# Kernel tuning notes

Hardware: AMD Instinct MI355X
Metric: run time of the kernel (lower is better)

Reference implementation:

```python
import math
import jax, jax.numpy as jnp
from jax import lax


D_MODEL = 2048
BATCH = 4
SEQ = 8192
DEPTH = 2
DEC_BATCH = 1
DEC_SEQ = 16384

N_EVEN = (DEPTH + 1) // 2
N_ODD = DEPTH // 2
EPS = 1e-6
A_WIDTH = D_MODEL // 2
A_HEAD = 64
A_HEADS = A_WIDTH // A_HEAD
A_DECAY_LORA = 64
A_ICL_LORA = 64
A_GATE_LORA = 128
A_COLS = 3 * A_WIDTH + 2 * A_DECAY_LORA + 2 * A_ICL_LORA + A_GATE_LORA
A_SPLITS = (A_WIDTH, 2 * A_WIDTH, 3 * A_WIDTH, 3 * A_WIDTH + 2 * A_DECAY_LORA, 3 * A_WIDTH + 2 * A_DECAY_LORA + 2 * A_ICL_LORA)
RWKV_GN_EPS = 64e-5
DECAY_SCALE = math.exp(-0.5)
B_WIDTH = D_MODEL - A_WIDTH
B_GROUP = 16
B_GROUPS = B_WIDTH // B_GROUP
B_STATE = 64
EVEN_IN = A_COLS + B_WIDTH
C_HEADS = 8
C_NOPE = 64
C_ROPE = 32
C_V = 128
C_Q_RANK = 512
C_KV_RANK = 256
ROPE_THETA = 10000.0
D_HEADS = 8
D_HEAD = 64
D_V = 2 * D_HEAD
SUBLN_EPS = 1e-5
N_BUCKETS = 32
MAX_DISTANCE = 128
ODD_SPLITS = (C_Q_RANK, C_Q_RANK + C_KV_RANK, C_Q_RANK + C_KV_RANK + C_ROPE, C_Q_RANK + C_KV_RANK + C_ROPE + D_HEADS * 2 * D_HEAD, C_Q_RANK + C_KV_RANK + C_ROPE + 2 * D_HEADS * 2 * D_HEAD)
ODD_IN = C_Q_RANK + C_KV_RANK + C_ROPE + 2 * D_HEADS * 2 * D_HEAD + D_HEADS * D_V
Q_BLOCK = 128
FFN_HIDDEN = 5632
N_MOD = 6


def _f32(t):
    return t.astype(jnp.float32)


def rmsnorm(x, g, eps=EPS):
    xf = _f32(x)
    y = xf * lax.rsqrt(jnp.mean(xf * xf, axis=-1, keepdims=True) + eps)
    return (y * _f32(g)).astype(x.dtype)


def centred_shift(x):
    xp = jnp.pad(x, ((0, 0), (1, 1), (0, 0)))
    return 0.5 * (xp[:, :-2] + xp[:, 2:])


def to_blocks(t):
    b, s = t.shape[0], t.shape[1]
    return jnp.moveaxis(t.reshape((b, s // Q_BLOCK, Q_BLOCK) + t.shape[2:]), 1, 0)


def from_blocks(t):
    t = jnp.moveaxis(t, 0, 1)
    return t.reshape((t.shape[0], t.shape[1] * t.shape[2]) + t.shape[3:])


def rwkv7_scan(r, w, k, v, kk, a, reverse):
    bsz, _, h, n = r.shape
    b = a * kk
    xs = tuple(jnp.moveaxis(t, 1, 0) for t in (r, w, k, v, kk, b))

    def step(state, inp):
        r_t, w_t, k_t, v_t, kk_t, b_t = inp
        sa = jnp.einsum('bhvk,bhk->bhv', state, kk_t)
        state = state * w_t[:, :, None, :] - sa[..., None] * b_t[:, :, None, :] + v_t[..., None] * k_t[:, :, None, :]
        return state, jnp.einsum('bhvk,bhk->bhv', state, r_t)

    s0 = jnp.zeros((bsz, h, n, n), jnp.float32)
    _, ys = lax.scan(step, s0, xs, reverse=reverse)
    return jnp.moveaxis(ys, 0, 1)


def rwkv7_mixer(pa, mu, w0, w_up, a0, a_up, g_up, k_k, k_a, r_k, lnx_g, lnx_b):
    bsz, s, _ = pa.shape
    pa = pa + mu * (centred_shift(pa) - pa)
    r, k, v, dw, da, dg = jnp.split(_f32(pa), A_SPLITS, axis=-1)
    dw = dw.reshape(bsz, s, 2, A_DECAY_LORA)
    da = da.reshape(bsz, s, 2, A_ICL_LORA)
    decay = jnp.exp(-DECAY_SCALE * jax.nn.sigmoid(_f32(w0) + jnp.einsum('bsdr,drc->bsdc', jnp.tanh(dw), _f32(w_up))))
    icl = jax.nn.sigmoid(_f32(a0) + jnp.einsum('bsdr,drc->bsdc', da, _f32(a_up)))
    g = jax.nn.sigmoid(dg) @ _f32(g_up)

    def heads(t):
        return t.reshape(bsz, s, A_HEADS, A_HEAD)

    kk = heads(k * _f32(k_k))
    kk = kk / jnp.maximum(jnp.sqrt(jnp.sum(kk * kk, axis=-1, keepdims=True)), 1e-12)
    r_h, v_h = heads(r), heads(v)
    y = jnp.zeros_like(r_h)
    bonus = jnp.zeros(r_h.shape[:-1] + (1,), jnp.float32)
    for d in range(2):
        k_dh = heads(k * (1.0 + (icl[:, :, d] - 1.0) * _f32(k_a)))
        y = y + rwkv7_scan(r_h, heads(decay[:, :, d]), k_dh, v_h, kk, heads(icl[:, :, d]), reverse=(d == 1))
        bonus = bonus + jnp.sum(r_h * k_dh * _f32(r_k), axis=-1, keepdims=True)
    mean = jnp.mean(y, axis=-1, keepdims=True)
    var = jnp.mean(jnp.square(y - mean), axis=-1, keepdims=True)
    y = ((y - mean) * lax.rsqrt(var + RWKV_GN_EPS)).reshape(bsz, s, A_WIDTH) * _f32(lnx_g) + _f32(lnx_b)
    y = y + (bonus * v_h).reshape(bsz, s, A_WIDTH)
    return (y * g).astype(pa.dtype)


def _complex_combine(e1, e2):
    a1r, a1i, b1r, b1i = e1
    a2r, a2i, b2r, b2i = e2
    return (a2r * a1r - a2i * a1i,
            a2r * a1i + a2i * a1r,
            a2r * b1r - a2i * b1i + b2r,
            a2r * b1i + a2i * b1r + b2i)


def s5_mixer(u, lam_re, lam_im, log_step, b_re, b_im, c_re, c_im, d_skip, w_glu, b_glu):
    bsz, s, _ = u.shape
    uf = _f32(u).reshape(bsz, s, B_GROUPS, B_GROUP)
    y = uf * _f32(d_skip).reshape(B_GROUPS, B_GROUP)
    for d in range(2):
        lr, li = _f32(lam_re[d]), _f32(lam_im[d])
        step = jnp.exp(_f32(log_step[d]))[:, None]
        mag = jnp.exp(lr * step)
        ar, ai = mag * jnp.cos(li * step), mag * jnp.sin(li * step)
        den = lr * lr + li * li
        nr, ni = ar - 1.0, ai
        fr, fi = (nr * lr + ni * li) / den, (ni * lr - nr * li) / den
        br, bi = _f32(b_re[d]), _f32(b_im[d])
        bbr = fr[..., None] * br - fi[..., None] * bi
        bbi = fr[..., None] * bi + fi[..., None] * br
        xr = jnp.einsum('bsgc,gpc->bsgp', uf, bbr)
        xi = jnp.einsum('bsgc,gpc->bsgp', uf, bbi)
        a_r = jnp.broadcast_to(ar, (1, s, B_GROUPS, B_STATE))
        a_i = jnp.broadcast_to(ai, (1, s, B_GROUPS, B_STATE))
        _, _, hr, hi = lax.associative_scan(_complex_combine, (a_r, a_i, xr, xi), reverse=(d == 1), axis=1)
        y = y + jnp.einsum('bsgp,gcp->bsgc', hr, _f32(c_re[d])) - jnp.einsum('bsgp,gcp->bsgc', hi, _f32(c_im[d]))
    z = jax.nn.gelu(y.reshape(bsz, s, B_WIDTH))
    z = z * jax.nn.sigmoid(z @ _f32(w_glu) + _f32(b_glu))
    return z.astype(u.dtype)


def rope_tables(s, dim):
    inv = 1.0 / (ROPE_THETA ** (jnp.arange(0, dim, 2, dtype=jnp.float32) / dim))
    ang = jnp.arange(s, dtype=jnp.float32)[:, None] * inv[None, :]
    return jnp.cos(ang), jnp.sin(ang)


def apply_rope(x, cos, sin):
    x1, x2 = jnp.split(_f32(x), 2, axis=-1)
    return jnp.concatenate([x1 * cos - x2 * sin, x1 * sin + x2 * cos], axis=-1).astype(x.dtype)


def mla_mixer(cq, ckv, kr, q_norm_g, kv_norm_g, w_uq, w_ukv):
    bsz, s, _ = cq.shape
    q = (rmsnorm(cq, q_norm_g) @ w_uq).reshape(bsz, s, C_HEADS, C_NOPE + C_ROPE)
    q_nope, q_rope = q[..., :C_NOPE], q[..., C_NOPE:]
    kv = (rmsnorm(ckv, kv_norm_g) @ w_ukv).reshape(bsz, s, C_HEADS, C_NOPE + C_V)
    k_nope, v = kv[..., :C_NOPE], kv[..., C_NOPE:]
    cos, sin = rope_tables(s, C_ROPE)
    q_rope = apply_rope(q_rope, cos[:, None, :], sin[:, None, :])
    k_rope = apply_rope(kr, cos, sin)
    scale = (C_NOPE + C_ROPE) ** -0.5

    def block(args):
        qn, qr = args
        sc = jnp.einsum('bqhd,bkhd->bhqk', qn, k_nope) + jnp.einsum('bqhd,bkd->bhqk', qr, k_rope)
        p = jax.nn.softmax(_f32(sc) * scale, axis=-1)
        return jnp.einsum('bhqk,bkhd->bqhd', p.astype(v.dtype), v)

    out = from_blocks(lax.map(block, (to_blocks(q_nope), to_blocks(q_rope))))
    return out.reshape(bsz, s, C_HEADS * C_V)


def t5_bucket(rel):
    half = N_BUCKETS // 2
    max_exact = half // 2
    n = jnp.abs(rel)
    large = max_exact + (jnp.log(jnp.maximum(n, 1).astype(jnp.float32) / max_exact) / math.log(MAX_DISTANCE / max_exact) * (half - max_exact)).astype(jnp.int32)
    large = jnp.minimum(large, half - 1)
    return jnp.where(rel > 0, half, 0) + jnp.where(n < max_exact, n, large)


def diff_mixer(q, k, v, rel_bias, lq1, lk1, lq2, lk2, subln_g, lambda_init):
    bsz, s = q.shape[0], q.shape[1]
    lam = jnp.exp(jnp.sum(_f32(lq1) * _f32(lk1))) - jnp.exp(jnp.sum(_f32(lq2) * _f32(lk2))) + lambda_init
    scale = D_HEAD ** -0.5
    kpos = jnp.arange(s, dtype=jnp.int32)

    def block(args):
        qb, blk = args
        qpos = blk * Q_BLOCK + jnp.arange(Q_BLOCK, dtype=jnp.int32)
        bias = jnp.moveaxis(_f32(rel_bias)[t5_bucket(kpos[None, :] - qpos[:, None])], -1, 0)
        sc = _f32(jnp.einsum('bqhmd,bkhmd->bhmqk', qb, k)) * scale + bias[None, :, None]
        p = jax.nn.softmax(sc, axis=-1)
        attn = p[:, :, 0] - lam * p[:, :, 1]
        return jnp.einsum('bhqk,bkhd->bqhd', attn.astype(v.dtype), v)

    nb = s // Q_BLOCK
    out = from_blocks(lax.map(block, (to_blocks(q), jnp.arange(nb, dtype=jnp.int32))))
    out = rmsnorm(out, subln_g, SUBLN_EPS) * (1.0 - lambda_init)
    return out.reshape(bsz, s, D_HEADS * D_V)


def conv_ffn(h, w_up, conv_w, conv_b, w_down):
# ... rest of the reference not shown
```

## Files before the change

### kernel.hip

```cpp
#include <hip/hip_runtime.h>
#include <hip/hip_cooperative_groups.h>
#include <cstdio>
#include <cstdint>
namespace cg = cooperative_groups;
typedef _Float16 hf;
using h8 = __attribute__((ext_vector_type(8))) _Float16;
using h4 = __attribute__((ext_vector_type(4))) _Float16;
using f4 = __attribute__((ext_vector_type(4))) float;
using u4 = __attribute__((ext_vector_type(4))) unsigned;

#define T_TOK 49152
#ifndef STOP_AT
#define STOP_AT 100
#endif
#define DI __device__ __forceinline__
constexpr size_t MiB = 1ull << 20;

struct Params {
  const float* in[48];
  float* out;
  char* ws;
  long stop;
};

// ... 14 lines not shown
constexpr size_t SM_BONUS = 5 * MiB;
constexpr size_t W0_IN = 0, W0_OUT = 9175040, W0_GLU = 13369344, W0_GUP = 14417920, W0_FUP = 14548992, W0_FDN = 37617664;
constexpr size_t W1_IN = 0, W1_OUT = 7929856, W1_UQ = 12124160, W1_UKV = 12517376, W1_FUP = 12910592, W1_FDN = 35979264;

DI int tidx() { int t = __builtin_amdgcn_workitem_id_x(); asm volatile("" : "+v"(t)); return t; }
DI float shx(float x, int m) {
  const int xi = __builtin_bit_cast(int, x); int r;
  switch (m) {
    case 1: r = __builtin_amdgcn_ds_swizzle(xi, 0x041f); break;
    case 2: r = __builtin_amdgcn_ds_swizzle(xi, 0x081f); break;
    case 4: r = __builtin_amdgcn_ds_swizzle(xi, 0x101f); break;
    case 8: r = __builtin_amdgcn_ds_swizzle(xi, 0x201f); break;
    case 16: r = __builtin_amdgcn_ds_swizzle(xi, 0x401f); break;
    default: r = __builtin_amdgcn_ds_bpermute(((tidx() & 63) ^ m) << 2, xi); break;
  }
  return __builtin_bit_cast(float, r);
}
DI int seq_of(int t) { return t < 32768 ? (t >> 13) : 4; }
DI int seq_start(int s) { return s < 4 ? s * 8192 : 32768; }
DI int seq_len(int s) { return s < 4 ? 8192 : 16384; }
DI float sigmoidf_(float x) { return 1.f / (1.f + __expf(-x)); }
DI h4 cvt4(f4 v) { h4 r; r[0] = (hf)v[0]; r[1] = (hf)v[1]; r[2] = (hf)v[2]; r[3] = (hf)v[3]; return r; }
DI void sincos_red(float x, float& s, float& c) {
  double a = (double)x; double n = rint(a * 0.15915494309189535); float r = (float)(a - n * 6.283185307179586);
  s = __sinf(r); c = __cosf(r);
}
DI float allred16(float x) {
  x += __builtin_bit_cast(float, __builtin_amdgcn_update_dpp(0, __builtin_bit_cast(int, x), 0x128, 0xf, 0xf, false));
  x += __builtin_bit_cast(float, __builtin_amdgcn_update_dpp(0, __builtin_bit_cast(int, x), 0x124, 0xf, 0xf, false));
  x += __builtin_bit_cast(float, __builtin_amdgcn_update_dpp(0, __builtin_bit_cast(int, x), 0x122, 0xf, 0xf, false));
  x += __builtin_bit_cast(float, __builtin_amdgcn_update_dpp(0, __builtin_bit_cast(int, x), 0x121, 0xf, 0xf, false));
  return x;
}
DI f4 mfma16(h8 a, h8 b, f4 c) { return __builtin_amdgcn_mfma_f32_16x16x32_f16(a, b, c, 0, 0, 0); }

__device__ __forceinline__ void cvt_t(const float* __restrict__ src, hf* __restrict__ dst, int K, int N, char* smem) {
  float* tile = (float*)smem;
  const int tk = K >> 6, tn = N >> 5, total = tk * tn, tid = tidx();
  for (int t = blockIdx.x; t < total; t += gridDim.x) {
    int kt = t / tn, nt = t - kt * tn;
    __syncthreads();
    int n = tid & 31, kr = tid >> 5;
#pragma unroll
    for (int i = 0; i < 8; ++i) tile[(kr + 8 * i) * 33 + n] = src[(size_t)(kt * 64 + kr + 8 * i) * N + nt * 32 + n];
    __syncthreads();
    int on = tid >> 3, ok = (tid & 7) * 8;
    h8 o;
#pragma unroll
    for (int e = 0; e < 8; ++e) o[e] = (hf)tile[(ok + e) * 33 + on];
    *(h8*)(dst + (size_t)(nt * 32 + on) * K + kt * 64 + ok) = o;
  }
}

__device__ __forceinline__ void adaln_phase(const Params& p, char* smem) {
  float* scs = (float*)smem;
  float* red = scs + 5 * 2048;
  float* mod = (float*)(p.ws + OFF_SMALL + SM_MOD);
  const int tid = tidx();
  __syncthreads();
  for (int i = tid; i < 5 * 2048; i += 256) {
    int s = i >> 11, k = i & 2047;
    float c = s < 4 ? p.in[2][s * 2048 + k] : p.in[3][k];
    scs[i] = c / (1.f + __expf(-c));
  }
  __syncthreads();
  for (int item = blockIdx.x; item < 384; item += gridDim.x) {
// ... 176 lines not shown
    float* xr = p.out + (size_t)t * 2048;
    float4 v[8]; float ss = 0.f;
#pragma unroll
    for (int i = 0; i < 8; ++i) { v[i] = ((const float4*)xr)[i * 64 + lane]; ss += v[i].x * v[i].x + v[i].y * v[i].y + v[i].z * v[i].z + v[i].w * v[i].w; }
#pragma unroll
    for (int o = 32; o; o >>= 1) ss += shx(ss, o);
    float r = rsqrtf(ss * (1.f / 2048.f) + 1e-6f);
#pragma unroll
    for (int i = 0; i < 8; ++i) {
      int idx = (i * 64 + lane) * 4;
      float4 g4 = *(const float4*)(p.in[47] + idx);
      float4 o; o.x = v[i].x * r * g4.x; o.y = v[i].y * r * g4.y; o.z = v[i].z * r * g4.z; o.w = v[i].w * r * g4.w;
      *(float4*)(xr + idx) = o;
    }
  }
}

struct GemmArgs { const hf* A; size_t lda, sA; const hf* Bt; size_t ldb, sB; int M, N, K, nb; };

#define EPI_BEGIN _Pragma("unroll") for (int mi = 0; mi < 8; ++mi) _Pragma("unroll") for (int ni = 0; ni < 8; ++ni) { \
    const int row = row0 + mi * 16 + fr; const int c = col0 + ni * 16 + fq * 4; const f4 v = acc[mi][ni]; (void)row; (void)c; (void)b;
#define EPI_END __builtin_amdgcn_sched_barrier(0); }

constexpr int G_LD = 72;
constexpr int G_STAGE = 512 * G_LD;
constexpr int DYN_LDS = 2 * G_STAGE * 2;

template <class Epi>
__device__ __forceinline__ void gemm_run(const GemmArgs g, Epi epi, char* smem) {
  hf* sbase = (hf*)smem;
  const int tid = tidx(), lane = tid & 63, wv = tid >> 6, wm = wv >> 1, wn = wv & 1, fr = lane & 15, fq = lane >> 4;
  const int tm = g.M >> 8, tn = (g.N + 255) >> 8, per = tm * tn, total = per * g.nb, nk = g.K >> 6;
  const int lr = tid >> 3, lc = (tid & 7) * 8;
  for (int tile = blockIdx.x; tile < total; tile += gridDim.x) {
    int gidx = tile;
    if (gridDim.x == 256 && (tile | 255) < total) { const int s = tile & 255; gidx = (tile & ~255) + (s & 7) * 32 + (s >> 3); }
    const int b = gidx / per, r = gidx - b * per;
    const int band = r / (tm * 8), rbn = r - band * tm * 8, bw = min(8, tn - band * 8);
    const int mt = rbn / bw, nt = band * 8 + rbn - mt * bw;
    const hf* Ap = g.A + (size_t)b * g.sA + (size_t)(mt * 256 + lr) * g.lda + lc;
    const hf* Bp = g.Bt + (size_t)b * g.sB + (size_t)(nt * 256 + lr) * g.ldb + lc;
    u4 ra[8], rb[8];
    f4 acc[8][8];
#pragma unroll
    for (int i = 0; i < 8; ++i)
#pragma unroll
      for (int j = 0; j < 8; ++j) acc[i][j] = (f4){0.f, 0.f, 0.f, 0.f};
    __syncthreads();
#pragma unroll
    for (int i = 0; i < 8; ++i) { ra[i] = *(const u4*)(Ap + (size_t)(32 * i) * g.lda); rb[i] = *(const u4*)(Bp + (size_t)(32 * i) * g.ldb); }
#pragma unroll
    for (int i = 0; i < 8; ++i) { *(u4*)(sbase + (lr + 32 * i) * G_LD + lc) = ra[i]; *(u4*)(sbase + (256 + lr + 32 * i) * G_LD + lc) = rb[i]; }
    if (nk > 1) {
#pragma unroll
      for (int i = 0; i < 8; ++i) { ra[i] = *(const u4*)(Ap + (size_t)(32 * i) * g.lda + 64); rb[i] = *(const u4*)(Bp + (size_t)(32 * i) * g.ldb + 64); }
    }
    __syncthreads();
    for (int kt = 0; kt < nk; ++kt) {
      if (kt + 1 < nk) {
        hf* st = sbase + ((kt + 1) & 1) * G_STAGE;
#pragma unroll
        for (int i = 0; i < 8; ++i) { *(u4*)(st + (lr + 32 * i) * G_LD + lc) = ra[i]; *(u4*)(st + (256 + lr + 32 * i) * G_LD + lc) = rb[i]; }
      }
      if (kt + 2 < nk) {
        const int ko = (kt + 2) * 64;
#pragma unroll
        for (int i = 0; i < 8; ++i) { ra[i] = *(const u4*)(Ap + (size_t)(32 * i) * g.lda + ko); rb[i] = *(const u4*)(Bp + (size_t)(32 * i) * g.ldb + ko); }
      }
      __builtin_amdgcn_sched_barrier(0);
      const hf* sA = sbase + (kt & 1) * G_STAGE + (wm * 128 + fr) * G_LD + fq * 8;
      const hf* sB = sbase + (kt & 1) * G_STAGE + (256 + wn * 128 + fr) * G_LD + fq * 8;
#pragma unroll
      for (int ks = 0; ks < 2; ++ks) {
        h8 af[8];
#pragma unroll
        for (int i = 0; i < 8; ++i) af[i] = *(const h8*)(sA + i * 16 * G_LD + ks * 32);
#pragma unroll
        for (int nh = 0; nh < 2; ++nh) {
          h8 bf[4];
#pragma unroll
          for (int i = 0; i < 4; ++i) bf[i] = *(const h8*)(sB + (nh * 4 + i) * 16 * G_LD + ks * 32);
#pragma unroll
          for (int mi = 0; mi < 8; ++mi)
#pragma unroll
            for (int ni = 0; ni < 4; ++ni) acc[mi][nh * 4 + ni] = mfma16(bf[ni], af[mi], acc[mi][nh * 4 + ni]);
          __builtin_amdgcn_sched_barrier(0);
        }
      }
      __syncthreads();
    }
    epi(acc, b, mt * 256 + wm * 128, nt * 256 + wn * 128, fr, fq);
  }
}

struct EpiInproj0 { hf* prw; hf* us5;
  DI void operator()(f4 (&acc)[8][8], int b, int row0, int col0, int fr, int fq) const {
    EPI_BEGIN
      if (c < 3456) *(h4*)(prw + (size_t)row * 3456 + c) = cvt4(v);
      else if (c < 4480) { int cu = c - 3456, g = cu >> 4, cc = cu & 15; *(h4*)(us5 + ((size_t)g * 1536 + (row >> 5)) * 768 + (row & 31) * 16 + cc) = cvt4(v); }
    EPI_END } };
struct EpiS5p1 { float* E;
  DI void operator()(f4 (&acc)[8][8], int b, int row0, int col0, int fr, int fq) const {
    EPI_BEGIN
      *(f4*)(E + ((size_t)b * 1536 + row) * 256 + c) = v;
    EPI_END } };
struct EpiS5p2 { hf* z16;
  DI void operator()(f4 (&acc)[8][8], int b, int row0, int col0, int fr, int fq) const {
    EPI_BEGIN
      int tok = row * 32 + (c >> 4), cc = c & 15; h4 o;
#pragma unroll
      for (int j = 0; j < 4; ++j) { float y = v[j] * (1.f / 256.f); float u = 0.7978845608f * (y + 0.044715f * y * y * y); float th = 1.f - 2.f / (1.f + __expf(2.f * u)); o[j] = (hf)(0.5f * y * (1.f + th)); }
      *(h4*)(z16 + (size_t)tok * 1024 + b * 16 + cc) = o;
    EPI_END } };
struct EpiGlu { const hf* z16; const float* bglu; hf* mix;
  DI void operator()(f4 (&acc)[8][8], int b, int row0, int col0, int fr, int fq) const {
    EPI_BEGIN
      h4 z = *(const h4*)(z16 + (size_t)row * 1024 + c); f4 bb = *(const f4*)(bglu + c); h4 o;
#pragma unroll
// ... 220 lines not shown
    for (int q = 0; q < 2; ++q) {
      h8 a = *(const h8*)(y0 + (size_t)t * 1024 + ch0 + q * 8), bq = *(const h8*)(y1 + (size_t)t * 1024 + ch0 + q * 8);
#pragma unroll
      for (int e = 0; e < 8; ++e) { y[q * 8 + e] = (float)a[e] + (float)bq[e]; sum += y[q * 8 + e]; }
    }
    sum += shx(sum, 1); sum += shx(sum, 2);
    float mean = sum * (1.f / 64.f), var = 0.f;
#pragma unroll
    for (int e = 0; e < 16; ++e) { float dd = y[e] - mean; var += dd * dd; }
    var += shx(var, 1); var += shx(var, 2);
    float rs = rsqrtf(var * (1.f / 64.f) + 64e-5f);
    float bon = bonus[((size_t)t * 16 + head) * 2] + bonus[((size_t)t * 16 + head) * 2 + 1];
#pragma unroll
    for (int q = 0; q < 2; ++q) {
      int col = 2048 + ch0 + q * 8;
      h8 cv = *(const h8*)(P + (size_t)t * 3456 + col), pv, nv;
      for (int e = 0; e < 8; ++e) { pv[e] = (hf)0; nv[e] = (hf)0; }
      if (pos > 0) pv = *(const h8*)(P + (size_t)(t - 1) * 3456 + col);
      if (pos < L - 1) nv = *(const h8*)(P + (size_t)(t + 1) * 3456 + col);
      h8 gg = *(const h8*)(g16 + (size_t)t * 1024 + ch0 + q * 8), o;
#pragma unroll
      for (int e = 0; e < 8; ++e) {
        int ch = ch0 + q * 8 + e;
        float cu = (float)cv[e]; float vm = cu + mu[col + e] * (0.5f * ((float)pv[e] + (float)nv[e]) - cu);
        float yn = (y[q * 8 + e] - mean) * rs * p.in[19][ch] + p.in[20][ch] + bon * vm;
        o[e] = (hf)(yn * (float)gg[e]);
      }
      *(h8*)(mix + (size_t)t * 2048 + ch0 + q * 8) = o;
    }
  }
}

__device__ __forceinline__ void convact_phase(const Params& p, int layer, int slab) {
  const hf* U = (const hf*)(p.ws + OFF_RB); hf* act = (hf*)(p.ws + OFF_ACT);
  const float* cw = p.in[44] + (size_t)layer * 3 * 11264; const float* cb = p.in[45] + (size_t)layer * 11264;
  const int lmask = slab == 2 ? 16383 : 8191;
  for (int idx = blockIdx.x * 256 + tidx(); idx < 16384 * 704; idx += gridDim.x * 256) {
    int row = idx / 704, f0 = (idx - row * 704) * 8, pos = row & lmask;
    bool hp = pos > 0, hn = pos < lmask;
    float res[2][8];
#pragma unroll
    for (int hh = 0; hh < 2; ++hh) {
      int col = f0 + hh * 5632;
      h8 cv = *(const h8*)(U + (size_t)row * 11264 + col), pv, nv;
      for (int e = 0; e < 8; ++e) { pv[e] = (hf)0; nv[e] = (hf)0; }
      if (hp) pv = *(const h8*)(U + (size_t)(row - 1) * 11264 + col);
      if (hn) nv = *(const h8*)(U + (size_t)(row + 1) * 11264 + col);
#pragma unroll
      for (int e = 0; e < 8; ++e)
        res[hh][e] = (float)pv[e] * cw[col + e] + (float)cv[e] * cw[11264 + col + e] + (float)nv[e] * cw[22528 + col + e] + cb[col + e];
    }
    h8 o;
#pragma unroll
    for (int e = 0; e < 8; ++e) { float gt = res[1][e]; o[e] = (hf)(gt * sigmoidf_(gt) * res[0][e]); }
    *(h8*)(act + (size_t)row * 5632 + f0) = o;
  }
}

__device__ __forceinline__ void mla_prep(const Params& p) {
  const hf* p1 = (const hf*)(p.ws + OFF_RB);
  hf* cqn = (hf*)(p.ws + OFF_MIX1); hf* ckvn = (hf*)(p.ws + OFF_MIX1 + 48 * MiB);
  hf* km = (hf*)(p.ws + OFF_RA + 72 * MiB);
  const int lane = tidx() & 63, gw = blockIdx.x * 4 + (tidx() >> 6), nw = gridDim.x * 4;
  if (blockIdx.x == 0 && tidx() == 0) {
    float s1 = 0.f, s2 = 0.f;
    for (int i = 0; i < 64; ++i) { s1 += p.in[37][i] * p.in[38][i]; s2 += p.in[39][i] * p.in[40][i]; }
    float* lamp = (float*)(p.ws + OFF_SMALL + SM_CNT) + 8;
    lamp[0] = __expf(s1) - __expf(s2) + 0.35550906759f;
  }
  for (int t = gw; t < T_TOK; t += nw) {
    const hf* row = p1 + (size_t)t * 2848;
    h8 a = *(const h8*)(row + lane * 8); float ss = 0.f;
#pragma unroll
    for (int e = 0; e < 8; ++e) ss += (float)a[e] * (float)a[e];
#pragma unroll
    for (int o = 32; o; o >>= 1) ss += shx(ss, o);
    float r = rsqrtf(ss * (1.f / 512.f) + 1e-6f); h8 o8;
#pragma unroll
    for (int e = 0; e < 8; ++e) o8[e] = (hf)((float)a[e] * r * p.in[33][lane * 8 + e]);
    *(h8*)(cqn + (size_t)t * 512 + lane * 8) = o8;
    h4 b4 = *(const h4*)(row + 512 + lane * 4); float s2 = 0.f;
#pragma unroll
    for (int e = 0; e < 4; ++e) s2 += (float)b4[e] * (float)b4[e];
#pragma unroll
    for (int o = 32; o; o >>= 1) s2 += shx(s2, o);
    float r2 = rsqrtf(s2 * (1.f / 256.f) + 1e-6f); h4 o4;
#pragma unroll
    for (int e = 0; e < 4; ++e) o4[e] = (hf)((float)b4[e] * r2 * p.in[34][lane * 4 + e]);
// ... 23 lines not shown
  }
}

constexpr int A_STG = 64 * 104 + 128 * 72;
template <int DQK, bool BIAS>
__device__ __forceinline__ void attn_pass(const hf* __restrict__ Q, int ldq, const hf* __restrict__ Kp, int ldk, const hf* __restrict__ VT,
                                          int s0, int L, int q0, float scale_l2, const float* sBias, f4 (&oacc)[8][4], char* smem) {
  constexpr int KS = DQK + 8, NKS = DQK / 32, NKL = DQK / 32;
  hf* sbase = (hf*)smem;
  const int tid = tidx(), lane = tid & 63, wv = tid >> 6, fr = lane & 15, fq = lane >> 4;
  h8 qf[4][NKS];
#pragma unroll
  for (int nq = 0; nq < 4; ++nq)
#pragma unroll
    for (int ks = 0; ks < NKS; ++ks) qf[nq][ks] = *(const h8*)(Q + (size_t)(s0 + q0 + wv * 64 + nq * 16 + fr) * ldq + ks * 32 + fq * 8);
  float mrun[4], lrun[4];
#pragma unroll
  for (int nq = 0; nq < 4; ++nq) { mrun[nq] = -1e30f; lrun[nq] = 0.f; }
#pragma unroll
  for (int md = 0; md < 8; ++md)
#pragma unroll
    for (int nq = 0; nq < 4; ++nq) oacc[md][nq] = (f4){0.f, 0.f, 0.f, 0.f};
  u4 rk[NKL], rv[4];
  auto loadKV = [&](int kt) {
    const int key0 = kt * 64;
#pragma unroll
    for (int i = 0; i < NKL; ++i) rk[i] = *(const u4*)(Kp + (size_t)(s0 + key0 + (tid >> 2)) * ldk + ((tid & 3) + 4 * i) * 8);
#pragma unroll
    for (int i = 0; i < 4; ++i) { int idx = tid + 256 * i, dv = idx >> 3, ch = idx & 7; rv[i] = *(const u4*)(VT + (size_t)dv * T_TOK + s0 + key0 + ch * 8); }
  };
  auto storeKV = [&](int st) {
    hf* sK = sbase + st * A_STG; hf* sVT = sK + 64 * 104;
#pragma unroll
    for (int i = 0; i < NKL; ++i) *(u4*)(sK + (tid >> 2) * KS + ((tid & 3) + 4 * i) * 8) = rk[i];
#pragma unroll
    for (int i = 0; i < 4; ++i) { int idx = tid + 256 * i, dv = idx >> 3, ch = idx & 7; *(u4*)(sVT + dv * 72 + ch * 8) = rv[i]; }
  };
  const int nkt = L >> 6;
  __syncthreads();
  loadKV(0); storeKV(0);
  if (nkt > 1) loadKV(1);
  __syncthreads();
  for (int kt = 0; kt < nkt; ++kt) {
    if (kt + 1 < nkt) storeKV((kt + 1) & 1);
    if (kt + 2 < nkt) loadKV(kt + 2);
    const hf* sK = sbase + (kt & 1) * A_STG; const hf* sVT = sK + 64 * 104;
    f4 sacc[4][4];
#pragma unroll
    for (int mk = 0; mk < 4; ++mk) {
      h8 kf[NKS];
#pragma unroll
      for (int ks = 0; ks < NKS; ++ks) kf[ks] = *(const h8*)(sK + (mk * 16 + fr) * KS + ks * 32 + fq * 8);
#pragma unroll
      for (int nq = 0; nq < 4; ++nq) {
        f4 a = {0.f, 0.f, 0.f, 0.f};
#pragma unroll
        for (int ks = 0; ks < NKS; ++ks) a = mfma16(kf[ks], qf[nq][ks], a);
        sacc[mk][nq] = a;
      }
    }
    h8 pf[4][2];
    const int key0 = kt * 64;
    bool uni = true; float add = 0.f;
    if (BIAS) {
      const int dmin = key0 - (q0 + 255), dmax = key0 + 63 - q0;
      uni = (dmax <= -91) || (dmin >= 91);
      add = dmax <= -91 ? sBias[0] : sBias[256];
    }
#pragma unroll
    for (int nq = 0; nq < 4; ++nq) {
      if (BIAS) {
        if (uni) {
#pragma unroll
          for (int mk = 0; mk < 4; ++mk)
#pragma unroll
            for (int j = 0; j < 4; ++j) sacc[mk][nq][j] = sacc[mk][nq][j] * scale_l2 + add;
        } else {
#pragma unroll
          for (int mk = 0; mk < 4; ++mk)
#pragma unroll
            for (int j = 0; j < 4; ++j) {
              int rel = (key0 + mk * 16 + fq * 4 + j) - (q0 + wv * 64 + nq * 16 + fr);
              rel = min(max(rel, -128), 128);
              sacc[mk][nq][j] = sacc[mk][nq][j] * scale_l2 + sBias[rel + 128];
            }
        }
      }
      float mx = -1e30f;
#pragma unroll
      for (int mk = 0; mk < 4; ++mk) mx = fmaxf(mx, fmaxf(fmaxf(sacc[mk][nq][0], sacc[mk][nq][1]), fmaxf(sacc[mk][nq][2], sacc[mk][nq][3])));
      mx = fmaxf(mx, shx(mx, 16)); mx = fmaxf(mx, shx(mx, 32));
      if (!BIAS) mx *= scale_l2;
      const bool upd = mx > mrun[nq] + 8.f;
      const float mnew = upd ? mx : mrun[nq];
      if (__builtin_amdgcn_ballot_w64(upd) != 0) {
        const float alpha = __builtin_amdgcn_exp2f(mrun[nq] - mnew);
        lrun[nq] *= alpha;
#pragma unroll
        for (int md = 0; md < 8; ++md) { oacc[md][nq][0] *= alpha; oacc[md][nq][1] *= alpha; oacc[md][nq][2] *= alpha; oacc[md][nq][3] *= alpha; }
      }
      mrun[nq] = mnew;
      float ps = 0.f;
#pragma unroll
      for (int mk = 0; mk < 4; ++mk)
#pragma unroll
        for (int j = 0; j < 4; ++j) {
          float pe = BIAS ? __builtin_amdgcn_exp2f(sacc[mk][nq][j] - mnew) : __builtin_amdgcn_exp2f(sacc[mk][nq][j] * scale_l2 - mnew);
          sacc[mk][nq][j] = pe; ps += pe;
        }
      lrun[nq] += ps;
#pragma unroll
      for (int s2 = 0; s2 < 2; ++s2)
#pragma unroll
        for (int i = 0; i < 8; ++i) pf[nq][s2][i] = (hf)sacc[2 * s2 + (i >> 2)][nq][i & 3];
    }
#pragma unroll
    for (int mh = 0; mh < 2; ++mh) {
      h8 vf[4][2];
#pragma unroll
      for (int m4 = 0; m4 < 4; ++m4)
#pragma unroll
        for (int s2 = 0; s2 < 2; ++s2) {
          h4 v0 = *(const h4*)(sVT + ((mh * 4 + m4) * 16 + fr) * 72 + s2 * 32 + fq * 4);
          h4 v1 = *(const h4*)(sVT + ((mh * 4 + m4) * 16 + fr) * 72 + s2 * 32 + 16 + fq * 4);
// ... 75 lines not shown
            for (int j = 0; j < 4; ++j) o[j] = (hf)(oacc[md][nq][j] * r * gg[j]);
            *(h4*)(dst + md * 16) = o;
          }
        }
      }
    }
  }
  while (true) {
    __syncthreads();
    if (tid == 0) sItem = atomicAdd(counter + 1, 1);
    __syncthreads();
    const int item = sItem;
    if (item >= 1536) break;
    int seq, h, qt;
    if (item < 512) { seq = 4; h = item >> 6; qt = item & 63; }
    else { int it = item - 512; seq = it >> 8; h = (it >> 5) & 7; qt = it & 31; }
    const int s0 = seq_start(seq), L = seq_len(seq), q0 = qt * 256;
    f4 oacc[8][4];
    attn_pass<96, false>(qm + h * 96, 768, km + h * 96, 768, vtm + (size_t)h * 128 * T_TOK, s0, L, q0, 0.10206207262f * 1.44269504089f, nullptr, oacc, smem);
#pragma unroll
    for (int nq = 0; nq < 4; ++nq)
#pragma unroll
      for (int md = 0; md < 8; ++md)
        *(h4*)(mix + (size_t)(s0 + q0 + wv * 64 + nq * 16 + fr) * 2048 + h * 128 + md * 16 + fq * 4) = cvt4(oacc[md][nq]);
  }
}

__device__ __forceinline__ void ffn_layer(const Params& p, cg::grid_group& grid, int layer, char* smem) {
  const hf* W = (const hf*)(p.ws + OFF_W);
  const hf* wup = W + (layer == 0 ? W0_FUP : W1_FUP); const hf* wdn = W + (layer == 0 ? W0_FDN : W1_FDN);
  const hf* h16 = (const hf*)(p.ws + OFF_RA);
  hf* u16 = (hf*)(p.ws + OFF_RB); hf* act = (hf*)(p.ws + OFF_ACT);
  const float* mod = (const float*)(p.ws + OFF_SMALL + SM_MOD) + (size_t)layer * 5 * 12288;
  for (int slab = 0; slab < 3; ++slab) {
    gemm_run(GemmArgs{h16 + (size_t)slab * 16384 * 2048, 2048, 0, wup, 2048, 0, 16384, 11264, 2048, 1}, EpiStore{u16, 11264}, smem);
    grid.sync();
    convact_phase(p, layer, slab);
    grid.sync();
    gemm_run(GemmArgs{act, 5632, 0, wdn, 5632, 0, 16384, 2048, 5632, 1}, EpiResid{p.out, mod + 5 * 2048, slab * 16384}, smem);
    grid.sync();
  }
}

__global__ void __launch_bounds__(256, 1) mega(Params p) {
  cg::grid_group grid = cg::this_grid();
  extern __shared__ __attribute__((aligned(16))) char smem[];
  hf* W = (hf*)(p.ws + OFF_W);
  float* mod = (float*)(p.ws + OFF_SMALL + SM_MOD);

  if (blockIdx.x == 0 && tidx() == 0) { int* cnt = (int*)(p.ws + OFF_SMALL + SM_CNT); cnt[0] = 0; cnt[1] = 0; cnt[2] = 0; cnt[3] = 0; }
  adaln_phase(p, smem);
  s5_tabA(p, smem);
  cvt_t(p.in[8], W + W0_IN, 2048, 4480, smem);
  cvt_t(p.in[9], W + W0_OUT, 2048, 2048, smem);
  cvt_t(p.in[29], W + W0_GLU, 1024, 1024, smem);
  cvt_t(p.in[15], W + W0_GUP, 128, 1024, smem);
  cvt_t(p.in[43], W + W0_FUP, 2048, 11264, smem);
  cvt_t(p.in[46], W + W0_FDN, 5632, 2048, smem);
  grid.sync();
  norm_phase(p, 0, 0, true);
  s5_tabB(p);
  grid.sync();
  gemm_run(GemmArgs{(const hf*)(p.ws + OFF_RA), 2048, 0, W + W0_IN, 2048, 0, T_TOK, 4480, 2048, 1},
           EpiInproj0{(hf*)(p.ws + OFF_RB), (hf*)(p.ws + OFF_US5)}, smem);
  grid.sync();
  gemm_run(GemmArgs{(const hf*)(p.ws + OFF_US5), 768, (size_t)1536 * 768, (const hf*)(p.ws + OFF_S5M), 512, (size_t)256 * 512, 1536, 256, 512, 64},
           EpiS5p1{(float*)(p.ws + OFF_RA)}, smem);
  grid.sync();
  s5_carry(p);
  grid.sync();
  gemm_run(GemmArgs{(const hf*)(p.ws + OFF_US5), 768, (size_t)1536 * 768, (const hf*)(p.ws + OFF_S5M + 16 * MiB), 768, (size_t)512 * 768, 1536, 512, 768, 64},
           EpiS5p2{(hf*)(p.ws + OFF_RA + 96 * MiB)}, smem);
  grid.sync();
  gemm_run(GemmArgs{(const hf*)(p.ws + OFF_RA + 96 * MiB), 1024, 0, W + W0_GLU, 1024, 0, T_TOK, 1024, 1024, 1},
           EpiGlu{(const hf*)(p.ws + OFF_RA + 96 * MiB), p.in[30], (hf*)(p.ws + OFF_MIX0)}, smem);
  gate_prep(p);
  grid.sync();
  gemm_run(GemmArgs{(const hf*)(p.ws + OFF_US5 + 96 * MiB), 128, 0, W + W0_GUP, 128, 0, T_TOK, 1024, 128, 1},
           EpiStore{(hf*)(p.ws + OFF_US5), 1024}, smem);
  rwkv_scan_phase(p, smem);
#ifdef DUP_RWKV
  grid.sync();
  rwkv_scan_phase(p, smem);
#endif
  grid.sync();
  rwkv_post(p);
  grid.sync();
  gemm_run(GemmArgs{(const hf*)(p.ws + OFF_MIX0), 2048, 0, W + W0_OUT, 2048, 0, T_TOK, 2048, 2048, 1},
           EpiResid{p.out, mod + 2 * 2048, 0}, smem);
  grid.sync();
  norm_phase(p, 0, 1, false);
  grid.sync();
  ffn_layer(p, grid, 0, smem);
  cvt_t(p.in[31], W + W1_IN, 2048, 3872, smem);
  cvt_t(p.in[32], W + W1_OUT, 2048, 2048, smem);
  cvt_t(p.in[35], W + W1_UQ, 512, 768, smem);
  cvt_t(p.in[36], W + W1_UKV, 256, 1536, smem);
  cvt_t(p.in[43] + (size_t)2048 * 11264, W + W1_FUP, 2048, 11264, smem);
  cvt_t(p.in[46] + (size_t)5632 * 2048, W + W1_FDN, 5632, 2048, smem);
  norm_phase(p, 1, 0, false);
  grid.sync();
  gemm_run(GemmArgs{(const hf*)(p.ws + OFF_RA), 2048, 0, W + W1_IN, 2048, 0, T_TOK, 3872, 2048, 1},
           EpiInproj1{(hf*)(p.ws + OFF_RB), (hf*)(p.ws + OFF_VTD)}, smem);
  grid.sync();
  mla_prep(p);
  grid.sync();
  gemm_run(GemmArgs{(const hf*)(p.ws + OFF_MIX1), 512, 0, W + W1_UQ, 512, 0, T_TOK, 768, 512, 1},
           EpiStore{(hf*)(p.ws + OFF_RA), 768}, smem);
  gemm_run(GemmArgs{(const hf*)(p.ws + OFF_MIX1 + 48 * MiB), 256, 0, W + W1_UKV, 256, 0, T_TOK, 1536, 256, 1},
           EpiUkv{(hf*)(p.ws + OFF_RA + 72 * MiB), (hf*)(p.ws + OFF_VTM)}, smem);
  grid.sync();
  q_rope(p);
  grid.sync();
  attn_phase(p, smem, 0);
#ifdef DUP_ATTN
  grid.sync();
  attn_phase(p, smem, 2);
#endif
  grid.sync();
  gemm_run(GemmArgs{(const hf*)(p.ws + OFF_MIX1), 2048, 0, W + W1_OUT, 2048, 0, T_TOK, 2048, 2048, 1},
           EpiResid{p.out, mod + (size_t)5 * 12288 + 2 * 2048, 0}, smem);
  grid.sync();
  norm_phase(p, 1, 1, false);
  grid.sync();
  ffn_layer(p, grid, 1, smem);
  final_norm(p);
}

extern "C" void kernel_launch(void* const* d_in, const int* in_sizes, int n_in, void* d_out, int out_size,
                              void* d_ws, size_t ws_size, hipStream_t stream) {
  static int grid_blocks = 0;
  if (!grid_blocks) {
    int dev = 0, cus = 0, per_cu = 0;
    (void)hipGetDevice(&dev);
    (void)hipDeviceGetAttribute(&cus, hipDeviceAttributeMultiprocessorCount, dev);
    (void)hipFuncSetAttribute((const void*)mega, hipFuncAttributeMaxDynamicSharedMemorySize, DYN_LDS);
    (void)hipOccupancyMaxActiveBlocksPerMultiprocessor(&per_cu, mega, 256, DYN_LDS);
    if (per_cu > 2) per_cu = 2;
    if (per_cu < 1) per_cu = 1;
    grid_blocks = cus * per_cu;
  }
  Params p{};
  for (int i = 0; i < 48; ++i) p.in[i] = (const float*)d_in[i];
  p.out = (float*)d_out; p.ws = (char*)d_ws; p.stop = STOP_AT;
  void* args[] = {&p};
  hipError_t e = hipLaunchCooperativeKernel((void*)mega, dim3(grid_blocks), dim3(256), args, DYN_LDS, stream);
  if (e != hipSuccess) fprintf(stderr, "cooperative launch failed: %s (grid %d)\n", hipGetErrorString(e), grid_blocks);
}
```

Before: 31.49 ms.

## Swizzle LDS tiles, use buffer loads, interleave GEMM staging, and overlap FFN slabs

The GEMM loop now issues raw buffer loads, XOR-swizzles LDS tile columns to cut bank conflicts, interleaves the next-stage LDS stores and global prefetches with the MFMA blocks, and pins accumulators to AGPRs through inline-asm MFMA. The attention loop computes scores before staging the next K/V tile and uses v_max3 for the row max. The FFN up-projection of the next slab is issued right after the current down-projection without a grid sync between them, and the conv-activation loop handles two elements per thread to get more loads in flight. The inline-asm MFMA and AGPR constraints may hurt scheduling or register allocation, and DUP_EW probe hooks are added but are off by default.

```diff
diff --git a/kernel.hip b/kernel.hip
--- a/kernel.hip
+++ b/kernel.hip
@@ -70,6 +70,8 @@
   x += __builtin_bit_cast(float, __builtin_amdgcn_update_dpp(0, __builtin_bit_cast(int, x), 0x121, 0xf, 0xf, false));
   return x;
 }
+DI float max3_(float a, float b, float c) { float r; asm("v_max3_f32 %0, %1, %2, %3" : "=v"(r) : "v"(a), "v"(b), "v"(c)); return r; }
+DI void mfma16_acc(f4& c, h8 a, h8 b) { asm("v_mfma_f32_16x16x32_f16 %0, %1, %2, %0" : "+a"(c) : "v"(a), "v"(b)); }
 DI f4 mfma16(h8 a, h8 b, f4 c) { return __builtin_amdgcn_mfma_f32_16x16x32_f16(a, b, c, 0, 0, 0); }
 
 __device__ __forceinline__ void cvt_t(const float* __restrict__ src, hf* __restrict__ dst, int K, int N, char* smem) {
@@ -312,14 +314,18 @@
   const int tid = tidx(), lane = tid & 63, wv = tid >> 6, wm = wv >> 1, wn = wv & 1, fr = lane & 15, fq = lane >> 4;
   const int tm = g.M >> 8, tn = (g.N + 255) >> 8, per = tm * tn, total = per * g.nb, nk = g.K >> 6;
   const int lr = tid >> 3, lc = (tid & 7) * 8;
+  const int lcw = ((tid & 7) ^ (((lr >> 2) ^ (lr >> 3)) & 1)) * 8;
+  const int fqs = (fq ^ (((fr >> 2) ^ (fr >> 3)) & 1)) * 8;
   for (int tile = blockIdx.x; tile < total; tile += gridDim.x) {
     int gidx = tile;
     if (gridDim.x == 256 && (tile | 255) < total) { const int s = tile & 255; gidx = (tile & ~255) + (s & 7) * 32 + (s >> 3); }
     const int b = gidx / per, r = gidx - b * per;
     const int band = r / (tm * 8), rbn = r - band * tm * 8, bw = min(8, tn - band * 8);
     const int mt = rbn / bw, nt = band * 8 + rbn - mt * bw;
-    const hf* Ap = g.A + (size_t)b * g.sA + (size_t)(mt * 256 + lr) * g.lda + lc;
-    const hf* Bp = g.Bt + (size_t)b * g.sB + (size_t)(nt * 256 + lr) * g.ldb + lc;
+    const __amdgpu_buffer_rsrc_t Ars = __builtin_amdgcn_make_buffer_rsrc((void*)(g.A + (size_t)b * g.sA + (size_t)(mt * 256) * g.lda), 0, 0x7fffffff, 0x00020000);
+    const __amdgpu_buffer_rsrc_t Brs = __builtin_amdgcn_make_buffer_rsrc((void*)(g.Bt + (size_t)b * g.sB + (size_t)(nt * 256) * g.ldb), 0, 0x7fffffff, 0x00020000);
+    const int aoff = (lr * (int)g.lda + lc) * 2, boff = (lr * (int)g.ldb + lc) * 2;
+    const int astep = 64 * (int)g.lda, bstep = 64 * (int)g.ldb;
     u4 ra[8], rb[8];
     f4 acc[8][8];
 #pragma unroll
@@ -328,28 +334,18 @@
       for (int j = 0; j < 8; ++j) acc[i][j] = (f4){0.f, 0.f, 0.f, 0.f};
     __syncthreads();
 #pragma unroll
-    for (int i = 0; i < 8; ++i) { ra[i] = *(const u4*)(Ap + (size_t)(32 * i) * g.lda); rb[i] = *(const u4*)(Bp + (size_t)(32 * i) * g.ldb); }
-#pragma unroll
-    for (int i = 0; i < 8; ++i) { *(u4*)(sbase + (lr + 32 * i) * G_LD + lc) = ra[i]; *(u4*)(sbase + (256 + lr + 32 * i) * G_LD + lc) = rb[i]; }
+    for (int i = 0; i < 8; ++i) { ra[i] = __builtin_amdgcn_raw_buffer_load_b128(Ars, aoff, i * astep, 0); rb[i] = __builtin_amdgcn_raw_buffer_load_b128(Brs, boff, i * bstep, 0); }
+#pragma unroll
+    for (int i = 0; i < 8; ++i) { *(u4*)(sbase + (lr + 32 * i) * G_LD + lcw) = ra[i]; *(u4*)(sbase + (256 + lr + 32 * i) * G_LD + lcw) = rb[i]; }
     if (nk > 1) {
 #pragma unroll
-      for (int i = 0; i < 8; ++i) { ra[i] = *(const u4*)(Ap + (size_t)(32 * i) * g.lda + 64); rb[i] = *(const u4*)(Bp + (size_t)(32 * i) * g.ldb + 64); }
+      for (int i = 0; i < 8; ++i) { ra[i] = __builtin_amdgcn_raw_buffer_load_b128(Ars, aoff, i * astep + 128, 0); rb[i] = __builtin_amdgcn_raw_buffer_load_b128(Brs, boff, i * bstep + 128, 0); }
     }
     __syncthreads();
     for (int kt = 0; kt < nk; ++kt) {
-      if (kt + 1 < nk) {
-        hf* st = sbase + ((kt + 1) & 1) * G_STAGE;
-#pragma unroll
-        for (int i = 0; i < 8; ++i) { *(u4*)(st + (lr + 32 * i) * G_LD + lc) = ra[i]; *(u4*)(st + (256 + lr + 32 * i) * G_LD + lc) = rb[i]; }
-      }
-      if (kt + 2 < nk) {
-        const int ko = (kt + 2) * 64;
-#pragma unroll
-        for (int i = 0; i < 8; ++i) { ra[i] = *(const u4*)(Ap + (size_t)(32 * i) * g.lda + ko); rb[i] = *(const u4*)(Bp + (size_t)(32 * i) * g.ldb + ko); }
-      }
-      __builtin_amdgcn_sched_barrier(0);
-      const hf* sA = sbase + (kt & 1) * G_STAGE + (wm * 128 + fr) * G_LD + fq * 8;
-      const hf* sB = sbase + (kt & 1) * G_STAGE + (256 + wn * 128 + fr) * G_LD + fq * 8;
+      const hf* sA = sbase + (kt & 1) * G_STAGE + (wm * 128 + fr) * G_LD + fqs;
+      const hf* sB = sbase + (kt & 1) * G_STAGE + (256 + wn * 128 + fr) * G_LD + fqs;
+      hf* st = sbase + ((kt + 1) & 1) * G_STAGE;
 #pragma unroll
       for (int ks = 0; ks < 2; ++ks) {
         h8 af[8];
@@ -360,10 +356,25 @@
           h8 bf[4];
 #pragma unroll
           for (int i = 0; i < 4; ++i) bf[i] = *(const h8*)(sB + (nh * 4 + i) * 16 * G_LD + ks * 32);
+          if (ks == 0 && kt + 1 < nk) {
+            if (nh == 0) {
+#pragma unroll
+              for (int i = 0; i < 8; ++i) *(u4*)(st + (lr + 32 * i) * G_LD + lcw) = ra[i];
+            } else {
+#pragma unroll
+              for (int i = 0; i < 8; ++i) *(u4*)(st + (256 + lr + 32 * i) * G_LD + lcw) = rb[i];
+            }
+          }
+          if (ks == 1 && nh == 0 && kt + 2 < nk) {
+            const int ko = (kt + 2) * 64;
+#pragma unroll
+            for (int i = 0; i < 8; ++i) { ra[i] = __builtin_amdgcn_raw_buffer_load_b128(Ars, aoff, i * astep + ko * 2, 0); rb[i] = __builtin_amdgcn_raw_buffer_load_b128(Brs, boff, i * bstep + ko * 2, 0); }
+          }
+          __builtin_amdgcn_sched_barrier(0);
 #pragma unroll
           for (int mi = 0; mi < 8; ++mi)
 #pragma unroll
-            for (int ni = 0; ni < 4; ++ni) acc[mi][nh * 4 + ni] = mfma16(bf[ni], af[mi], acc[mi][nh * 4 + ni]);
+            for (int ni = 0; ni < 4; ++ni) mfma16_acc(acc[mi][nh * 4 + ni], bf[ni], af[mi]);
           __builtin_amdgcn_sched_barrier(0);
         }
       }
@@ -650,28 +661,44 @@
 }
 
 __device__ __forceinline__ void convact_phase(const Params& p, int layer, int slab) {
-  const hf* U = (const hf*)(p.ws + OFF_RB); hf* act = (hf*)(p.ws + OFF_ACT);
+  const hf* __restrict__ U = (const hf*)(p.ws + OFF_RB); hf* __restrict__ act = (hf*)(p.ws + OFF_ACT);
   const float* cw = p.in[44] + (size_t)layer * 3 * 11264; const float* cb = p.in[45] + (size_t)layer * 11264;
   const int lmask = slab == 2 ? 16383 : 8191;
-  for (int idx = blockIdx.x * 256 + tidx(); idx < 16384 * 704; idx += gridDim.x * 256) {
-    int row = idx / 704, f0 = (idx - row * 704) * 8, pos = row & lmask;
-    bool hp = pos > 0, hn = pos < lmask;
-    float res[2][8];
-#pragma unroll
-    for (int hh = 0; hh < 2; ++hh) {
-      int col = f0 + hh * 5632;
-      h8 cv = *(const h8*)(U + (size_t)row * 11264 + col), pv, nv;
-      for (int e = 0; e < 8; ++e) { pv[e] = (hf)0; nv[e] = (hf)0; }
-      if (hp) pv = *(const h8*)(U + (size_t)(row - 1) * 11264 + col);
-      if (hn) nv = *(const h8*)(U + (size_t)(row + 1) * 11264 + col);
-#pragma unroll
-      for (int e = 0; e < 8; ++e)
-        res[hh][e] = (float)pv[e] * cw[col + e] + (float)cv[e] * cw[11264 + col + e] + (float)nv[e] * cw[22528 + col + e] + cb[col + e];
-    }
-    h8 o;
-#pragma unroll
-    for (int e = 0; e < 8; ++e) { float gt = res[1][e]; o[e] = (hf)(gt * sigmoidf_(gt) * res[0][e]); }
-    *(h8*)(act + (size_t)row * 5632 + f0) = o;
+  const int N = 16384 * 704, stride = gridDim.x * 256;
+  for (int idx0 = blockIdx.x * 256 + tidx(); idx0 < N; idx0 += 2 * stride) {
+    h8 cv[2][2], pv[2][2], nv[2][2]; int rowv[2], f0v[2];
+    const bool ok1 = idx0 + stride < N;
+#pragma unroll
+    for (int u = 0; u < 2; ++u) {
+      const int idx = (u == 0 || ok1) ? idx0 + u * stride : idx0;
+      const int row = idx / 704, f0 = (idx - row * 704) * 8, pos = row & lmask;
+      rowv[u] = row; f0v[u] = f0;
+#pragma unroll
+      for (int hh = 0; hh < 2; ++hh) {
+        const int col = f0 + hh * 5632;
+        cv[u][hh] = *(const h8*)(U + (size_t)row * 11264 + col);
+#pragma unroll
+        for (int e = 0; e < 8; ++e) { pv[u][hh][e] = (hf)0; nv[u][hh][e] = (hf)0; }
+        if (pos > 0) pv[u][hh] = *(const h8*)(U + (size_t)(row - 1) * 11264 + col);
+        if (pos < lmask) nv[u][hh] = *(const h8*)(U + (size_t)(row + 1) * 11264 + col);
+      }
+    }
+#pragma unroll
+    for (int u = 0; u < 2; ++u) {
+      if (u == 1 && !ok1) break;
+      float res[2][8];
+#pragma unroll
+      for (int hh = 0; hh < 2; ++hh) {
+        const int col = f0v[u] + hh * 5632;
+#pragma unroll
+        for (int e = 0; e < 8; ++e)
+          res[hh][e] = (float)pv[u][hh][e] * cw[col + e] + (float)cv[u][hh][e] * cw[11264 + col + e] + (float)nv[u][hh][e] * cw[22528 + col + e] + cb[col + e];
+      }
+      h8 o;
+#pragma unroll
+      for (int e = 0; e < 8; ++e) { float gt = res[1][e]; o[e] = (hf)(gt * sigmoidf_(gt) * res[0][e]); }
+      *(h8*)(act + (size_t)rowv[u] * 5632 + f0v[u]) = o;
+    }
   }
 }
 
@@ -761,7 +788,7 @@
   auto storeKV = [&](int st) {
     hf* sK = sbase + st * A_STG; hf* sVT = sK + 64 * 104;
 #pragma unroll
-    for (int i = 0; i < NKL; ++i) *(u4*)(sK + (tid >> 2) * KS + ((tid & 3) + 4 * i) * 8) = rk[i];
+    for (int i = 0; i < NKL; ++i) *(u4*)(sK + (tid >> 2) * KS + (((tid & 3) ^ (((tid >> 4) ^ (tid >> 5)) & 1)) + 4 * i) * 8) = rk[i];
 #pragma unroll
     for (int i = 0; i < 4; ++i) { int idx = tid + 256 * i, dv = idx >> 3, ch = idx & 7; *(u4*)(sVT + dv * 72 + ch * 8) = rv[i]; }
   };
@@ -771,23 +798,23 @@
   if (nkt > 1) loadKV(1);
   __syncthreads();
   for (int kt = 0; kt < nkt; ++kt) {
+    const hf* sK = sbase + (kt & 1) * A_STG; const hf* sVT = sK + 64 * 104;
+    f4 sacc[4][4];
+#pragma unroll
+    for (int mk = 0; mk < 4; ++mk) {
+      h8 kf[NKS];
+#pragma unroll
+      for (int ks = 0; ks < NKS; ++ks) kf[ks] = *(const h8*)(sK + (mk * 16 + fr) * KS + ks * 32 + (fq ^ (((fr >> 2) ^ (fr >> 3)) & 1)) * 8);
+#pragma unroll
+      for (int nq = 0; nq < 4; ++nq) {
+        f4 a = {0.f, 0.f, 0.f, 0.f};
+#pragma unroll
+        for (int ks = 0; ks < NKS; ++ks) a = mfma16(kf[ks], qf[nq][ks], a);
+        sacc[mk][nq] = a;
+      }
+    }
     if (kt + 1 < nkt) storeKV((kt + 1) & 1);
     if (kt + 2 < nkt) loadKV(kt + 2);
-    const hf* sK = sbase + (kt & 1) * A_STG; const hf* sVT = sK + 64 * 104;
-    f4 sacc[4][4];
-#pragma unroll
-    for (int mk = 0; mk < 4; ++mk) {
-      h8 kf[NKS];
-#pragma unroll
-      for (int ks = 0; ks < NKS; ++ks) kf[ks] = *(const h8*)(sK + (mk * 16 + fr) * KS + ks * 32 + fq * 8);
-#pragma unroll
-      for (int nq = 0; nq < 4; ++nq) {
-        f4 a = {0.f, 0.f, 0.f, 0.f};
-#pragma unroll
-        for (int ks = 0; ks < NKS; ++ks) a = mfma16(kf[ks], qf[nq][ks], a);
-        sacc[mk][nq] = a;
-      }
-    }
     h8 pf[4][2];
     const int key0 = kt * 64;
     bool uni = true; float add = 0.f;
@@ -817,8 +844,8 @@
       }
       float mx = -1e30f;
 #pragma unroll
-      for (int mk = 0; mk < 4; ++mk) mx = fmaxf(mx, fmaxf(fmaxf(sacc[mk][nq][0], sacc[mk][nq][1]), fmaxf(sacc[mk][nq][2], sacc[mk][nq][3])));
-      mx = fmaxf(mx, shx(mx, 16)); mx = fmaxf(mx, shx(mx, 32));
+      for (int mk = 0; mk < 4; ++mk) { mx = max3_(mx, sacc[mk][nq][0], sacc[mk][nq][1]); mx = max3_(mx, sacc[mk][nq][2], sacc[mk][nq][3]); }
+      mx = max3_(mx, shx(mx, 16), mx); mx = max3_(mx, shx(mx, 32), mx);
       if (!BIAS) mx *= scale_l2;
       const bool upd = mx > mrun[nq] + 8.f;
       const float mnew = upd ? mx : mrun[nq];
@@ -960,12 +987,15 @@
   const hf* h16 = (const hf*)(p.ws + OFF_RA);
   hf* u16 = (hf*)(p.ws + OFF_RB); hf* act = (hf*)(p.ws + OFF_ACT);
   const float* mod = (const float*)(p.ws + OFF_SMALL + SM_MOD) + (size_t)layer * 5 * 12288;
+  gemm_run(GemmArgs{h16, 2048, 0, wup, 2048, 0, 16384, 11264, 2048, 1}, EpiStore{u16, 11264}, smem);
+  grid.sync();
+#pragma unroll
   for (int slab = 0; slab < 3; ++slab) {
-    gemm_run(GemmArgs{h16 + (size_t)slab * 16384 * 2048, 2048, 0, wup, 2048, 0, 16384, 11264, 2048, 1}, EpiStore{u16, 11264}, smem);
-    grid.sync();
     convact_phase(p, layer, slab);
     grid.sync();
     gemm_run(GemmArgs{act, 5632, 0, wdn, 5632, 0, 16384, 2048, 5632, 1}, EpiResid{p.out, mod + 5 * 2048, slab * 16384}, smem);
+    if (slab < 2)
+      gemm_run(GemmArgs{h16 + (size_t)(slab + 1) * 16384 * 2048, 2048, 0, wup, 2048, 0, 16384, 11264, 2048, 1}, EpiStore{u16, 11264}, smem);
     grid.sync();
   }
 }
@@ -988,6 +1018,10 @@
   grid.sync();
   norm_phase(p, 0, 0, true);
   s5_tabB(p);
+#ifdef DUP_EW
+  norm_phase(p, 0, 0, true);
+  s5_tabB(p);
+#endif
   grid.sync();
   gemm_run(GemmArgs{(const hf*)(p.ws + OFF_RA), 2048, 0, W + W0_IN, 2048, 0, T_TOK, 4480, 2048, 1},
            EpiInproj0{(hf*)(p.ws + OFF_RB), (hf*)(p.ws + OFF_US5)}, smem);
@@ -996,6 +1030,9 @@
            EpiS5p1{(float*)(p.ws + OFF_RA)}, smem);
   grid.sync();
   s5_carry(p);
+#ifdef DUP_EW
+  s5_carry(p);
+#endif
   grid.sync();
   gemm_run(GemmArgs{(const hf*)(p.ws + OFF_US5), 768, (size_t)1536 * 768, (const hf*)(p.ws + OFF_S5M + 16 * MiB), 768, (size_t)512 * 768, 1536, 512, 768, 64},
            EpiS5p2{(hf*)(p.ws + OFF_RA + 96 * MiB)}, smem);
@@ -1003,6 +1040,9 @@
   gemm_run(GemmArgs{(const hf*)(p.ws + OFF_RA + 96 * MiB), 1024, 0, W + W0_GLU, 1024, 0, T_TOK, 1024, 1024, 1},
            EpiGlu{(const hf*)(p.ws + OFF_RA + 96 * MiB), p.in[30], (hf*)(p.ws + OFF_MIX0)}, smem);
   gate_prep(p);
+#ifdef DUP_EW
+  gate_prep(p);
+#endif
   grid.sync();
   gemm_run(GemmArgs{(const hf*)(p.ws + OFF_US5 + 96 * MiB), 128, 0, W + W0_GUP, 128, 0, T_TOK, 1024, 128, 1},
            EpiStore{(hf*)(p.ws + OFF_US5), 1024}, smem);
@@ -1013,11 +1053,17 @@
 #endif
   grid.sync();
   rwkv_post(p);
+#ifdef DUP_EW
+  rwkv_post(p);
+#endif
   grid.sync();
   gemm_run(GemmArgs{(const hf*)(p.ws + OFF_MIX0), 2048, 0, W + W0_OUT, 2048, 0, T_TOK, 2048, 2048, 1},
            EpiResid{p.out, mod + 2 * 2048, 0}, smem);
   grid.sync();
   norm_phase(p, 0, 1, false);
+#ifdef DUP_EW
+  norm_phase(p, 0, 1, false);
+#endif
   grid.sync();
   ffn_layer(p, grid, 0, smem);
   cvt_t(p.in[31], W + W1_IN, 2048, 3872, smem);
@@ -1027,11 +1073,17 @@
   cvt_t(p.in[43] + (size_t)2048 * 11264, W + W1_FUP, 2048, 11264, smem);
   cvt_t(p.in[46] + (size_t)5632 * 2048, W + W1_FDN, 5632, 2048, smem);
   norm_phase(p, 1, 0, false);
+#ifdef DUP_EW
+  norm_phase(p, 1, 0, false);
+#endif
   grid.sync();
   gemm_run(GemmArgs{(const hf*)(p.ws + OFF_RA), 2048, 0, W + W1_IN, 2048, 0, T_TOK, 3872, 2048, 1},
            EpiInproj1{(hf*)(p.ws + OFF_RB), (hf*)(p.ws + OFF_VTD)}, smem);
   grid.sync();
   mla_prep(p);
+#ifdef DUP_EW
+  mla_prep(p);
+#endif
   grid.sync();
   gemm_run(GemmArgs{(const hf*)(p.ws + OFF_MIX1), 512, 0, W + W1_UQ, 512, 0, T_TOK, 768, 512, 1},
            EpiStore{(hf*)(p.ws + OFF_RA), 768}, smem);
@@ -1050,6 +1102,9 @@
            EpiResid{p.out, mod + (size_t)5 * 12288 + 2 * 2048, 0}, smem);
   grid.sync();
   norm_phase(p, 1, 1, false);
+#ifdef DUP_EW
+  norm_phase(p, 1, 1, false);
+#endif
   grid.sync();
   ffn_layer(p, grid, 1, smem);
   final_norm(p);
```

After: 29.47 ms. -6.4%, faster.
